# Performance work log

Measured on AMD Instinct MI355X. Metric: run time of the kernel, lower is better.

Reference implementation:

```python
"""Hybrid decoder trunk: DEPTH layers of a Griffin-style parallel-branch hybrid block.

Each layer:
  h = RMSNorm(x)
  z = h @ W_in   (single combined projection; columns partitioned among all branches and the branch gates)
  branch A: chunked causal gMLP spatial gating (chunks of 128, 4 channel groups, lower-triangular 128x128 W_s)
  branch B: conv(4) -> RG-LRU (block-diagonal gates, a_t = sigmoid(L)^(8 r_t)) times GeLU gate branch
  branch C: sliding-window (128) GQA with QK-norm, partial rotary (first 16 of 64 dims, theta 5e5), per-head sinks
  branch D: 4-head cross-attention into 256 memory tokens (QK-norm, no rotary)
  each branch -> D_MODEL via its block of W_branch; merged as sum_b sigmoid(gate_b(h)) * p_b; then W_out; residual add
  x = x + W2 relu(W1 RMSNorm(x))^2   (squared-ReLU MLP, hidden 4*D_MODEL)

Inputs: x (BATCH, SEQ, D_MODEL), mem (BATCH, 256, D_MODEL), per-layer weights stacked on a leading DEPTH axis.
Output: (BATCH, SEQ, D_MODEL).
"""
import jax, jax.numpy as jnp
from jax import lax
import numpy as np

D_MODEL = 1024
BATCH = 2
SEQ = 8192
DEPTH = 4

N_MEM = 256
EPS = 1e-6
N_BRANCH = 4
BRANCH_W = D_MODEL // 2
GM_W = BRANCH_W
GM_GROUPS = 4
GM_CHUNK = 128
LRU_W = BRANCH_W
LRU_BLOCKS = 8
LRU_CONV = 4
LRU_C = 8.0
HEAD_DIM = 64
SWA_HEADS = BRANCH_W // HEAD_DIM
SWA_KV = 2
WINDOW = 128
ROPE_THETA = 500000.0
ROT_DIM = HEAD_DIM // 4
XA_HEADS = 4
XA_DIM = BRANCH_W // XA_HEADS
D_FF = 4 * D_MODEL

IN_SIZES = [2 * GM_W, 2 * LRU_W, SWA_HEADS * HEAD_DIM, SWA_KV * HEAD_DIM, SWA_KV * HEAD_DIM,
            XA_HEADS * XA_DIM, N_BRANCH * D_MODEL]
D_IN = sum(IN_SIZES)
IN_SPLITS = [int(v) for v in np.cumsum(IN_SIZES)[:-1]]


def rmsnorm(x, g):
    xf = x.astype(jnp.float32)
    y = xf * lax.rsqrt(jnp.mean(xf * xf, axis=-1, keepdims=True) + EPS)
    return (y * g.astype(jnp.float32)).astype(x.dtype)


def rope_tables(seq):
    pos = jnp.arange(seq, dtype=jnp.float32)
    inv = ROPE_THETA ** (-jnp.arange(0, ROT_DIM, 2, dtype=jnp.float32) / ROT_DIM)
    ang = pos[:, None] * inv[None, :]
    return jnp.cos(ang), jnp.sin(ang)


def partial_rope(x, cos, sin):
    xf = x.astype(jnp.float32)
    half = ROT_DIM // 2
    x1, x2, xp = xf[..., :half], xf[..., half:ROT_DIM], xf[..., ROT_DIM:]
    c = cos[None, :, None, :]
    s = sin[None, :, None, :]
    out = jnp.concatenate([x1 * c - x2 * s, x2 * c + x1 * s, xp], axis=-1)
    return out.astype(x.dtype)


def gmlp_branch(z, v_gain, ws, bs):
    B, S, _ = z.shape
    z = jax.nn.gelu(z)
    u, v = jnp.split(z, 2, axis=-1)
    v = rmsnorm(v, v_gain)
    nc = S // GM_CHUNK
    v = v.reshape(B, nc, GM_CHUNK, GM_GROUPS, GM_W // GM_GROUPS)
    causal = jnp.tril(jnp.ones((GM_CHUNK, GM_CHUNK), dtype=bool))
    w = jnp.where(causal[None], ws, jnp.zeros_like(ws))
    s = jnp.einsum('gts,bnsgc->bntgc', w, v) + bs.T[:, :, None]
    return u * s.reshape(B, S, GM_W)


def rglru_branch(z, conv_w, conv_b, wr, br, wi, bi, lam):
    B, S, _ = z.shape
    xb, gb = jnp.split(z, 2, axis=-1)
    xp = jnp.pad(xb, ((0, 0), (LRU_CONV - 1, 0), (0, 0)))
    xc = conv_b + xp[:, 0:S] * conv_w[0]
    for k in range(1, LRU_CONV):
        xc = xc + xp[:, k:k + S] * conv_w[k]
    xh = xc.reshape(B, S, LRU_BLOCKS, LRU_W // LRU_BLOCKS)
    r_gate = jax.nn.sigmoid(jnp.einsum('bshi,hij->bshj', xh, wr).reshape(B, S, LRU_W) + br)
    i_gate = jax.nn.sigmoid(jnp.einsum('bshi,hij->bshj', xh, wi).reshape(B, S, LRU_W) + bi)
    log_a = -LRU_C * r_gate.astype(jnp.float32) * jax.nn.softplus(-lam.astype(jnp.float32))
    a = jnp.exp(log_a)
    mult = jnp.sqrt(-jnp.expm1(2.0 * log_a))
    b_in = xc.astype(jnp.float32) * i_gate.astype(jnp.float32) * mult

    def combine(lhs, rhs):
        a1, b1 = lhs
        a2, b2 = rhs
        return a1 * a2, a2 * b1 + b2

    _, h = lax.associative_scan(combine, (a, b_in), axis=1)
    return jax.nn.gelu(gb) * h.astype(gb.dtype)


def swa_branch(q, k, v, q_gain, k_gain, sinks, cos, sin):
    B, S, _ = q.shape
    G = SWA_HEADS // SWA_KV
    nb = S // WINDOW
    q = partial_rope(rmsnorm(q.reshape(B, S, SWA_HEADS, HEAD_DIM), q_gain), cos, sin)
    k = partial_rope(rmsnorm(k.reshape(B, S, SWA_KV, HEAD_DIM), k_gain), cos, sin)
    v = v.reshape(B, S, SWA_KV, HEAD_DIM)
    qb = q.reshape(B, nb, WINDOW, SWA_KV, G, HEAD_DIM)
    kb = k.reshape(B, nb, WINDOW, SWA_KV, HEAD_DIM)
    vb = v.reshape(B, nb, WINDOW, SWA_KV, HEAD_DIM)
    pad = ((0, 0), (1, 0), (0, 0), (0, 0), (0, 0))
    kk = jnp.concatenate([jnp.pad(kb, pad)[:, :-1], kb], axis=2)
    vv = jnp.concatenate([jnp.pad(vb, pad)[:, :-1], vb], axis=2)
    scores = jnp.einsum('bnikgd,bnjkd->bnkgij', qb, kk).astype(jnp.float32) * (HEAD_DIM ** -0.5)
    qi = jnp.arange(WINDOW)[:, None]
    kj = jnp.arange(2 * WINDOW)[None, :]
    diff = qi + WINDOW - kj
    band = (diff >= 0) & (diff < WINDOW)
    first_ok = (jnp.arange(nb)[:, None, None] > 0) | (kj[None] >= WINDOW)
    valid = band[None] & first_ok
    scores = jnp.where(valid[None, :, None, None], scores, -jnp.inf)
    sink = sinks.astype(jnp.float32).reshape(SWA_KV, G)[None, None, :, :, None, None]
    m = jnp.maximum(jnp.max(scores, axis=-1, keepdims=True), sink)
    p = jnp.exp(scores - m)
    p = p / (jnp.sum(p, axis=-1, keepdims=True) + jnp.exp(sink - m))
    o = jnp.einsum('bnkgij,bnjkd->bnikgd', p.astype(vv.dtype), vv)
    return o.reshape(B, S, SWA_HEADS * HEAD_DIM)


def cross_branch(q, mem_n, w_kv, q_gain, k_gain):
    B, S, _ = q.shape
    M = mem_n.shape[1]
    q = rmsnorm(q.reshape(B, S, XA_HEADS, XA_DIM), q_gain)
    k, v = jnp.split(mem_n @ w_kv, 2, axis=-1)
    k = rmsnorm(k.reshape(B, M, XA_HEADS, XA_DIM), k_gain)
    v = v.reshape(B, M, XA_HEADS, XA_DIM)
    s = jnp.einsum('bshd,bmhd->bhsm', q, k).astype(jnp.float32) * (XA_DIM ** -0.5)
    p = jax.nn.softmax(s, axis=-1)
    o = jnp.einsum('bhsm,bmhd->bshd', p.astype(v.dtype), v)
    return o.reshape(B, S, XA_HEADS * XA_DIM)


def setup_inputs(seed: int = 0) -> dict:
    key = jax.random.key(seed)
    ks = jax.random.split(key, 32)
    f32 = jnp.float32
    nrm = lambda k, shape, scale: jax.random.normal(k, shape, f32) * scale
    gain = lambda k, shape: 1.0 + 0.01 * jax.random.normal(k, shape, f32)
    L = DEPTH
    a_c = jax.random.uniform(ks[12], (L, LRU_W), f32, 0.9, 0.999)
    a0 = a_c ** (1.0 / LRU_C)
    lam = jnp.log(a0) - jnp.log1p(-a0)
    return {
        "x": nrm(ks[0], (BATCH, SEQ, D_MODEL), 1.0),
        "mem": nrm(ks[1], (BATCH, N_MEM, D_MODEL), 1.0),
        "norm_mix": gain(ks[2], (L, D_MODEL)),
        "norm_mem": gain(ks[3], (L, D_MODEL)),
        "norm_mlp": gain(ks[4], (L, D_MODEL)),
        "w_in": nrm(ks[5], (L, D_MODEL, D_IN), D_MODEL ** -0.5),
        "b_gate": nrm(ks[6], (L, N_BRANCH, D_MODEL), 0.01),
        "gm_v_gain": gain(ks[7], (L, GM_W)),
        "gm_ws": nrm(ks[8], (L, GM_GROUPS, GM_CHUNK, GM_CHUNK), GM_CHUNK ** -0.5),
        "gm_bs": gain(ks[9], (L, GM_GROUPS, GM_CHUNK)),
        "lru_conv_w": nrm(ks[10], (L, LRU_CONV, LRU_W), LRU_CONV ** -0.5),
        "lru_conv_b": nrm(ks[11], (L, LRU_W), 0.01),
        "lru_wr": nrm(ks[13], (L, LRU_BLOCKS, LRU_W // LRU_BLOCKS, LRU_W // LRU_BLOCKS), (LRU_W // LRU_BLOCKS) ** -0.5),
        "lru_br": nrm(ks[14], (L, LRU_W), 0.01),
        "lru_wi": nrm(ks[15], (L, LRU_BLOCKS, LRU_W // LRU_BLOCKS, LRU_W // LRU_BLOCKS), (LRU_W // LRU_BLOCKS) ** -0.5),
        "lru_bi": nrm(ks[16], (L, LRU_W), 0.01),
        "lru_lambda": lam,
        "swa_q_gain": gain(ks[17], (L, HEAD_DIM)),
        "swa_k_gain": gain(ks[18], (L, HEAD_DIM)),
        "swa_sinks": nrm(ks[19], (L, SWA_HEADS), 0.5),
        "w_mem_kv": nrm(ks[20], (L, D_MODEL, 2 * XA_HEADS * XA_DIM), D_MODEL ** -0.5),
        "xa_q_gain": gain(ks[21], (L, XA_DIM)),
        "xa_k_gain": gain(ks[22], (L, XA_DIM)),
        "w_branch": nrm(ks[23], (L, N_BRANCH, BRANCH_W, D_MODEL), BRANCH_W ** -0.5),
        "w_out": nrm(ks[24], (L, D_MODEL, D_MODEL), D_MODEL ** -0.5),
        "w_ff1": nrm(ks[25], (L, D_MODEL, D_FF), D_MODEL ** -0.5),
        "w_ff2": nrm(ks[26], (L, D_FF, D_MODEL), D_FF ** -0.5),
    }


def reference(x, mem, norm_mix, norm_mem, norm_mlp, w_in, b_gate, gm_v_gain, gm_ws, gm_bs,
              lru_conv_w, lru_conv_b, lru_wr, lru_br, lru_wi, lru_bi, lru_lambda,
              swa_q_gain, swa_k_gain, swa_sinks, w_mem_kv, xa_q_gain, xa_k_gain,
              w_branch, w_out, w_ff1, w_ff2):
    B, S, D = x.shape
    cos, sin = rope_tables(S)
    for l in range(DEPTH):
        h = rmsnorm(x, norm_mix[l])
        z = h @ w_in[l]
        z_gm, z_lru, q_s, k_s, v_s, q_x, z_gate = jnp.split(z, IN_SPLITS, axis=-1)
        mem_n = rmsnorm(mem, norm_mem[l])
        o_gm = gmlp_branch(z_gm, gm_v_gain[l], gm_ws[l], gm_bs[l])
        o_lru = rglru_branch(z_lru, lru_conv_w[l], lru_conv_b[l], lru_wr[l], lru_br[l],
                             lru_wi[l], lru_bi[l], lru_lambda[l])
        o_swa = swa_branch(q_s, k_s, v_s, swa_q_gain[l], swa_k_gain[l], swa_sinks[l], cos, sin)
        o_xa = cross_branch(q_x, mem_n, w_mem_kv[l], xa_q_gain[l], xa_k_gain[l])
        o = jnp.stack([o_gm, o_lru, o_swa, o_xa], axis=2)
        p = jnp.einsum('bsnc,ncd->bsnd', o, w_branch[l])
        g = jax.nn.sigmoid(z_gate.reshape(B, S, N_BRANCH, D) + b_gate[l])
        x = x + jnp.sum(g * p, axis=2) @ w_out[l]
        h = rmsnorm(x, norm_mlp[l])
        x = x + jnp.square(jax.nn.relu(h @ w_ff1[l])) @ w_ff2[l]
    return x
```

## Files before the change

kernel.hip:

```cpp
#include <hip/hip_runtime.h>
#include <hip/hip_cooperative_groups.h>
#include <cstdio>
#include <cstdint>
namespace cg = cooperative_groups;

#define LAS __attribute__((address_space(3)))
#define GAS __attribute__((address_space(1)))
typedef unsigned short bf16_t;
typedef short bf16x8 __attribute__((ext_vector_type(8)));
typedef float f32x4 __attribute__((ext_vector_type(4)));
typedef unsigned u32x4 __attribute__((ext_vector_type(4)));
typedef unsigned u32x2 __attribute__((ext_vector_type(2)));

constexpr int M = 16384, D = 1024, DIN = 7424, NZA = 3328, NZG = 4096, FF = 4096, DEPTH = 4, NO = 2048;
constexpr float EPS = 1e-6f;
constexpr size_t MiB = 1u << 20;
constexpr size_t WS_CTL = 0, CTL_ZERO_BYTES = 64 * 1024;
constexpr size_t WS_WIN = 2 * MiB, WS_WBR = 17 * MiB, WS_WOUT = 21 * MiB, WS_WFF1 = 23 * MiB, WS_WFF2 = 31 * MiB, WS_WKV = 39 * MiB;
constexpr size_t WS_MEMN = 47 * MiB, WS_MEMKV = 48 * MiB, WS_SSQ = 52 * MiB, WS_CARRY = 53 * MiB, WS_XB = 54 * MiB;
constexpr size_t WS_ZA = 86 * MiB, WS_S = 86 * MiB, WS_MB = 150 * MiB, WS_ZG = 190 * MiB, WS_O = 318 * MiB, WS_LY = 382 * MiB, WS_LP = 414 * MiB, WS_MEMK = 446 * MiB, WS_MEMVT = 448 * MiB, WS_SPL = 450 * MiB, WS_AGG = 451 * MiB, WS_INC = 453 * MiB, WS_END = 455 * MiB;
static_assert(WS_ZA + (size_t)M * NZA * 2 <= WS_ZG && WS_MB + (size_t)M * D * 2 <= WS_ZG && WS_WIN + (size_t)DIN * D * 2 <= WS_WBR, "ws map");

constexpr int LDS_BYTES = 147456, MISC_OFF = LDS_BYTES - 256;

__device__ __forceinline__ float bf2f(bf16_t h) { return __uint_as_float((unsigned)h << 16); }
__device__ __forceinline__ unsigned f2bf(float f) { unsigned u = __float_as_uint(f); return (u + 0x7fffu + ((u >> 16) & 1u)) >> 16; }
__device__ __forceinline__ unsigned pk2(float lo, float hi) { return f2bf(lo) | (f2bf(hi) << 16); }
__device__ __forceinline__ unsigned cvt_pk_bf16(float lo, float hi) { unsigned r; asm volatile("v_cvt_pk_bf16_f32 %0, %1, %2" : "=v"(r) : "v"(lo), "v"(hi)); return r; }
#define UNPACK8(VV, f, o) do { (f)[(o) + 0] = __uint_as_float((VV)[0] << 16); (f)[(o) + 1] = __uint_as_float((VV)[0] & 0xffff0000u); (f)[(o) + 2] = __uint_as_float((VV)[1] << 16); (f)[(o) + 3] = __uint_as_float((VV)[1] & 0xffff0000u); \
    (f)[(o) + 4] = __uint_as_float((VV)[2] << 16); (f)[(o) + 5] = __uint_as_float((VV)[2] & 0xffff0000u); (f)[(o) + 6] = __uint_as_float((VV)[3] << 16); (f)[(o) + 7] = __uint_as_float((VV)[3] & 0xffff0000u); } while (0)
#define PACK8(f, o) ((u32x4){pk2((f)[(o) + 0], (f)[(o) + 1]), pk2((f)[(o) + 2], (f)[(o) + 3]), pk2((f)[(o) + 4], (f)[(o) + 5]), pk2((f)[(o) + 6], (f)[(o) + 7])})
__device__ __forceinline__ float gelu_t(float x) { const float u = 0.7978845608028654f * (x + 0.044715f * x * x * x); return x * __builtin_amdgcn_rcpf(1.f + __expf(-2.f * u)); }
__device__ __forceinline__ float sigmoid_f(float x) { return __builtin_amdgcn_rcpf(1.f + __expf(-x)); }
__device__ __forceinline__ float row_rstd(const float* ssq, int row) {
    const f32x4* p = (const f32x4*)(ssq + (size_t)row * 16);
    const f32x4 a = p[0], b = p[1], c = p[2], d = p[3];
    const float s = (((a.x + a.y) + (a.z + a.w)) + ((b.x + b.y) + (b.z + b.w))) + (((c.x + c.y) + (c.z + c.w)) + ((d.x + d.y) + (d.z + d.w)));
    return rsqrtf(s * (1.f / 1024.f) + EPS);
}
#define LDS_WAIT() asm volatile("s_waitcnt lgkmcnt(0)" ::: "memory")
__device__ __forceinline__ int opaque_tid() { int t = threadIdx.x; asm volatile("" : "+v"(t)); return t; }

namespace pg8 {
constexpr int BM = 256, BK = 64, HALF = 128, HTB = HALF * BK * 2, STAGE_BYTES = 8 * HTB, NXCD = 8, WGM = 8;
__host__ __device__ __forceinline__ int lds_byte(int r, int c) { const int st = (r >> 4) * 2 + (c >> 5), rr = r & 15, cc = c & 31, ob = rr * 64 + cc * 2; return st * 1024 + (ob ^ (((ob >> 9) & 1) << 5)); }
__host__ __device__ __forceinline__ void stage_rc(int b, int& R, int& C) { const int st = b / 1024, sb = b % 1024, swz = sb ^ (((sb >> 9) & 1) << 5); R = (st >> 1) * 16 + swz / 64; C = (st & 1) * 32 + (swz % 64) / 2; }
__host__ __device__ __forceinline__ int perm32(int rho) { const int n = rho >> 4, i = rho & 15; return 8 * (i >> 2) + 4 * n + (i & 3); }

struct Unit { int pm, pn, b; };
struct Gemm { const bf16_t* A; const bf16_t* Bt; };

struct SchedStd {
    int nM, nN, nwg, G, c; size_t as, bs;
    __device__ void init(int M_, int N_, int G_, int c_, int lda, int ldb) { nM = M_ / BM; nN = N_ / BM; nwg = nM * nN; G = G_; c = c_; as = (size_t)BM * lda * 2; bs = (size_t)BM * ldb * 2; }
    __device__ bool tile(long L, Unit& u) const {
        if (L >= nwg) return false;
        int wgid = (int)L; { const int q = nwg / NXCD, r = nwg % NXCD, xcd = wgid % NXCD, off = wgid / NXCD; wgid = (xcd < r ? xcd * (q + 1) : r * (q + 1) + (xcd - r) * q) + off; }
        const int nig = WGM * nN, gid = wgid / nig, fm = gid * WGM, gsz = (nM - fm) < WGM ? (nM - fm) : WGM;
        u.pm = fm + ((wgid % nig) % gsz); u.pn = (wgid % nig) / gsz; u.b = 0; return true;
    }
    __device__ bool next(int i, Unit& u) const { return tile((long)i * G + c, u); }
    __device__ size_t aoff(const Unit& u) const { return (size_t)u.pm * as; }
    __device__ size_t boff(const Unit& u) const { return (size_t)u.pn * bs; }
};
struct SchedMerge {
    SchedStd t;
    __device__ bool next(int i, Unit& u) const { if (!t.tile((long)(i >> 2) * t.G + t.c, u)) return false; u.b = i & 3; return true; }
    __device__ size_t aoff(const Unit& u) const { return (size_t)u.pm * t.as + (size_t)u.b * 1024; }
    __device__ size_t boff(const Unit& u) const { return (size_t)u.pn * t.bs + (size_t)u.b * 1024; }
};
struct SchedKV {
    int c;
    __device__ bool next(int i, Unit& u) const { if (i > 0 || c >= 32) return false; u.b = c >> 3; u.pm = (c & 7) >> 2; u.pn = c & 3; return true; }
    __device__ size_t aoff(const Unit& u) const { return (size_t)u.pm * 256 * 1024 * 2; }
    __device__ size_t boff(const Unit& u) const { return ((size_t)u.b * 1024 + (size_t)u.pn * 256) * 1024 * 2; }
};

struct EpiZ {
    static constexpr bool PERM = true, KEEPS = false;
    bf16_t* za; bf16_t* zg; const float* ssq; const float* bgate;
    __device__ __forceinline__ void operator()(const f32x4 (&acc)[2][2][4][2], const Unit& u, int wr, int wc, int fr, int fq) const {
        const int row0 = u.pm * BM + wr * 64 + fr, pn = u.pn;
        bf16_t* base; int ldc, colt, mode;
        if (pn < 13) { base = za; ldc = NZA; colt = pn * 256; mode = (pn < 4 || pn == 6 || pn == 7) ? 1 : 0; }
        else { base = zg; ldc = NZG; colt = (pn - 13) * 256; mode = 2; }
        const int col0 = colt + wc * 32 + 8 * fq;
        f32x4 bv[2][2];
#pragma unroll
        for (int bj = 0; bj < 2; ++bj)
#pragma unroll
            for (int n = 0; n < 2; ++n) bv[bj][n] = (mode == 2) ? *(const f32x4*)(bgate + col0 + bj * HALF + 4 * n) : (f32x4){0.f, 0.f, 0.f, 0.f};
#pragma unroll
        for (int ai = 0; ai < 2; ++ai) {
            float rsm[4];
#pragma unroll
            for (int m = 0; m < 4; ++m) rsm[m] = row_rstd(ssq, row0 + ai * HALF + m * 16);
            asm volatile("" ::: "memory");
#pragma unroll
            for (int m = 0; m < 4; ++m) {
                const int row = row0 + ai * HALF + m * 16; const float rs = rsm[m];
                bf16_t* rowp = base + (size_t)row * ldc + col0;
#pragma unroll
                for (int bj = 0; bj < 2; ++bj) {
                    f32x4 v0 = acc[ai][bj][m][0] * rs, v1 = acc[ai][bj][m][1] * rs;
                    if (mode == 1) {
#pragma unroll
                        for (int e = 0; e < 4; ++e) { v0[e] = gelu_t(v0[e]); v1[e] = gelu_t(v1[e]); }
                    } else if (mode == 2) {
                        v0 = v0 + bv[bj][0]; v1 = v1 + bv[bj][1];
#pragma unroll
                        for (int e = 0; e < 4; ++e) { v0[e] = sigmoid_f(v0[e]); v1[e] = sigmoid_f(v1[e]); }
                    }
                    u32x4 w; w.x = cvt_pk_bf16(v0[0], v0[1]); w.y = cvt_pk_bf16(v0[2], v0[3]); w.z = cvt_pk_bf16(v1[0], v1[1]); w.w = cvt_pk_bf16(v1[2], v1[3]);
                    *(u32x4*)(rowp + bj * HALF) = w;
                }
            }
            asm volatile("" ::: "memory");
        }
    }
};
struct EpiFF1 {
    static constexpr bool PERM = true, KEEPS = false;
    bf16_t* f; const float* ssq;
    __device__ __forceinline__ void operator()(const f32x4 (&acc)[2][2][4][2], const Unit& u, int wr, int wc, int fr, int fq) const {
        const int row0 = u.pm * BM + wr * 64 + fr, col0 = u.pn * BM + wc * 32 + 8 * fq;
#pragma unroll
        for (int ai = 0; ai < 2; ++ai) {
            float rsm[4];
#pragma unroll
            for (int m = 0; m < 4; ++m) rsm[m] = row_rstd(ssq, row0 + ai * HALF + m * 16);
            asm volatile("" ::: "memory");
#pragma unroll
            for (int m = 0; m < 4; ++m) {
                const int row = row0 + ai * HALF + m * 16; const float rs = rsm[m];
                bf16_t* rowp = f + (size_t)row * FF + col0;
#pragma unroll
                for (int bj = 0; bj < 2; ++bj) {
                    f32x4 v0 = acc[ai][bj][m][0] * rs, v1 = acc[ai][bj][m][1] * rs;
#pragma unroll
                    for (int e = 0; e < 4; ++e) { const float a = fmaxf(v0[e], 0.f), b = fmaxf(v1[e], 0.f); v0[e] = a * a; v1[e] = b * b; }
                    u32x4 w; w.x = cvt_pk_bf16(v0[0], v0[1]); w.y = cvt_pk_bf16(v0[2], v0[3]); w.z = cvt_pk_bf16(v1[0], v1[1]); w.w = cvt_pk_bf16(v1[2], v1[3]);
                    *(u32x4*)(rowp + bj * HALF) = w;
                }
            }
            asm volatile("" ::: "memory");
        }
    }
};
// ... 223 lines not shown
        __builtin_amdgcn_s_waitcnt(0);
        unsigned nloc = b.st[0], nx = b.st[1];
        const unsigned bxcc = xb_xcc_id();
        if (nloc == 0u) { xcd_barrier_complete(bar, bxcc, nloc, nx); b.st[0] = nloc; b.st[1] = nx; }
        const unsigned old = xb_add(&bar[XB_XSUB(bxcc)], 1u);
        const unsigned gen = old / nloc;
        if (old + 1u == (gen + 1u) * nloc) {
            __builtin_amdgcn_fence(__ATOMIC_RELEASE, "agent");
            asm volatile("s_waitcnt vmcnt(0)" ::: "memory");
            const unsigned og = xb_add(&bar[XB_TOP], 1u);
            const unsigned tg = og / nx;
            if (og + 1u == (tg + 1u) * nx) xb_add(&bar[XB_TOPGEN], 1u);
            else XB_SPIN(xb_ld(&bar[XB_TOPGEN]) == tg, bar);
            __builtin_amdgcn_fence(__ATOMIC_ACQUIRE, "agent");
            xb_add(&bar[XB_XGEN(bxcc)], 1u);
            asm volatile("s_waitcnt vmcnt(0)" ::: "memory");
        } else {
            XB_SPIN(xb_ld(&bar[XB_XGEN(bxcc)]) == gen, bar);
            __builtin_amdgcn_fence(__ATOMIC_ACQUIRE, "agent");
            asm volatile("s_waitcnt vmcnt(0)" ::: "memory");
        }
    }
    __syncthreads();
}

struct Args { const float* in[27]; float* out; unsigned char* ws; };
enum { I_X = 0, I_MEM, I_NMIX, I_NMEM, I_NMLP, I_WIN, I_BGATE, I_GMVG, I_GMWS, I_GMBS, I_CONVW, I_CONVB, I_WR, I_BR, I_WI, I_BI, I_LAM, I_SQG, I_SKG, I_SINK, I_WKV, I_XQG, I_XKG, I_WBR, I_WOUT, I_WFF1, I_WFF2 };
struct Ctx {
    const float* const* in; float* x;
    bf16_t *wt_in, *wt_br, *wt_out, *wt_ff1, *wt_ff2, *wt_kv, *memn, *memkv, *xb, *za, *zg, *mb, *o;
    float *ssq, *carryA, *carryH, *S, *ly, *lp;
    bf16_t *memK, *memVt;
    float* spl;
    unsigned long long *agg, *inc;
};

__device__ __forceinline__ void transpose_item(const float* W, int N, bf16_t* WT, int ldk, int koff, const float* gain, LAS float* scr, int item, int lane) {
    const int nblk = N / 32, kb = item / nblk, nb = item % nblk, k0 = 64 * kb, n0 = 32 * nb;
#pragma unroll 8
    for (int i = 0; i < 32; ++i) { const int kk = 2 * i + (lane >> 5); float v = W[(size_t)(k0 + kk) * N + n0 + (lane & 31)]; if (gain) v *= gain[k0 + kk]; scr[kk * 33 + (lane & 31)] = v; }
    LDS_WAIT(); asm volatile("" ::: "memory");
    const int c = lane & 7;
#pragma unroll
    for (int j = 0; j < 4; ++j) { const int n = (lane >> 3) + 8 * j; const LAS float* s = scr + (8 * c) * 33 + n;
        u32x4 o; o.x = pk2(s[0 * 33], s[1 * 33]); o.y = pk2(s[2 * 33], s[3 * 33]); o.z = pk2(s[4 * 33], s[5 * 33]); o.w = pk2(s[6 * 33], s[7 * 33]);
        *(u32x4*)(WT + (size_t)(n0 + n) * ldk + koff + k0 + 8 * c) = o; }
    LDS_WAIT(); asm volatile("" ::: "memory");
}
__device__ __forceinline__ float wave_sum(float v) {
#pragma unroll
    for (int o = 1; o < 64; o <<= 1) v += __shfl_xor(v, o);
    return v;
}
__device__ __forceinline__ void conv_w(const Ctx& C, int which, int l, int item, LAS float* scr, int lane) {
    if (which == 0) transpose_item(C.in[I_WIN] + (size_t)l * D * DIN, DIN, C.wt_in, D, 0, C.in[I_NMIX] + l * D, scr, item, lane);
    else if (which == 1) { const int b = item >> 8; transpose_item(C.in[I_WBR] + (size_t)(l * 4 + b) * 512 * D, D, C.wt_br, 2048, b * 512, nullptr, scr, item & 255, lane); }
    else if (which == 2) transpose_item(C.in[I_WOUT] + (size_t)l * D * D, D, C.wt_out, D, 0, nullptr, scr, item, lane);
    else if (which == 3) transpose_item(C.in[I_WFF1] + (size_t)l * D * FF, FF, C.wt_ff1, D, 0, C.in[I_NMLP] + l * D, scr, item, lane);
    else if (which == 4) transpose_item(C.in[I_WFF2] + (size_t)l * FF * D, D, C.wt_ff2, FF, 0, nullptr, scr, item, lane);
    else transpose_item(C.in[I_WKV] + (size_t)l * D * D, D, C.wt_kv + (size_t)l * D * D, D, 0, C.in[I_NMEM] + l * D, scr, item, lane);
}
constexpr int IT_WIN = 16 * 232, IT_WBR = 1024, IT_WOUT = 512, IT_WFF1 = 2048, IT_WFF2 = 2048, IT_WKV = 512;

#ifndef REP_SWA
#define REP_SWA 1
#endif
// ... 473 lines not shown
            for (int e = 0; e < 4; ++e) { const int kj = (ws2 + kk) * 16 + 4 * fq + e, dd = kj - qi; const bool valid = (dd >= 1) && (dd <= 128) && ((nb > 0) || (kj >= 128));
                const float sv = valid ? acc[kk][e] : -INFINITY; acc[kk][e] = sv; mx = fmaxf(mx, sv); }
        mx = fmaxf(mx, __shfl_xor(mx, 16)); mx = fmaxf(mx, __shfl_xor(mx, 32));
        float lsum = 0.f;
#pragma unroll
        for (int kk = 0; kk < 10; ++kk)
#pragma unroll
            for (int e = 0; e < 4; ++e) { const float pv = __expf(acc[kk][e] - mx); acc[kk][e] = pv; lsum += pv; }
        lsum += __shfl_xor(lsum, 16); lsum += __shfl_xor(lsum, 32);
        lsum += __expf(sink - mx);
        const float inv = 1.f / lsum;
        bf16x8 pf[5];
#pragma unroll
        for (int j = 0; j < 5; ++j) { u32x4 wv; wv[0] = cvt_pk_bf16(acc[2 * j][0], acc[2 * j][1]); wv[1] = cvt_pk_bf16(acc[2 * j][2], acc[2 * j][3]); wv[2] = cvt_pk_bf16(acc[2 * j + 1][0], acc[2 * j + 1][1]); wv[3] = cvt_pk_bf16(acc[2 * j + 1][2], acc[2 * j + 1][3]); pf[j] = __builtin_bit_cast(bf16x8, wv); }
        bf16_t* op = C.o + row * NO + 1024 + h * 64 + 4 * fq;
#pragma unroll
        for (int db = 0; db < 4; ++db) {
            f32x4 o = (f32x4){0.f, 0.f, 0.f, 0.f};
#pragma unroll
            for (int j = 0; j < 5; ++j) { const bf16x8 vf = *(const LAS bf16x8*)(Vt + (db * 16 + fr) * 272 + (ws2 + 2 * j) * 16 + 8 * fq); o = MFMA16(vf, pf[j], o); }
            *(u32x2*)(op + db * 16) = (u32x2){cvt_pk_bf16(o[0] * inv, o[1] * inv), cvt_pk_bf16(o[2] * inv, o[3] * inv)};
        }
    }
    __syncthreads();
}

__device__ __forceinline__ void gm_item_mfma(LAS unsigned char* lds, const Ctx& C, int l, int tile, int g) {
    const int tid = opaque_tid(), lane = tid & 63, w = __builtin_amdgcn_readfirstlane(tid >> 6), fr = lane & 15, fq = lane >> 4;
    LAS bf16_t* Wl = (LAS bf16_t*)lds;
    LAS bf16_t* vT = Wl + 128 * 144;
    LAS float* rsv = (LAS float*)(vT + 128 * 144);
    const int row0 = tile * 128;
    {
        const int tok = tid >> 2, sub = tid & 3;
        const u32x4* vp = (const u32x4*)(C.za + (size_t)(row0 + tok) * NZA + 512 + sub * 128);
        float ss = 0.f;
#pragma unroll
        for (int i = 0; i < 16; ++i) { float f[8]; const u32x4 wv = vp[i]; UNPACK8(wv, f, 0);
#pragma unroll
            for (int e = 0; e < 8; ++e) ss += f[e] * f[e]; }
        ss += __shfl_xor(ss, 1); ss += __shfl_xor(ss, 2);
        if (sub == 0) rsv[tok] = rsqrtf(ss * (1.f / 512.f) + EPS);
        const u32x4* gp = (const u32x4*)(C.za + (size_t)(row0 + tok) * NZA + 512 + g * 128 + sub * 32);
#pragma unroll
        for (int i = 0; i < 4; ++i) { const u32x4 wv = gp[i];
#pragma unroll
            for (int e = 0; e < 4; ++e) { vT[(sub * 32 + 8 * i + 2 * e) * 144 + tok] = (bf16_t)(wv[e] & 0xffffu); vT[(sub * 32 + 8 * i + 2 * e + 1) * 144 + tok] = (bf16_t)(wv[e] >> 16); } }
    }
    __syncthreads();
    {
        const int t = tid >> 2, s0 = (tid & 3) * 32;
        const f32x4* wp = (const f32x4*)(C.in[I_GMWS] + ((size_t)(l * 4 + g) * 128 + t) * 128 + s0);
#pragma unroll
        for (int i = 0; i < 4; ++i) { const f32x4 a = wp[2 * i], b2 = wp[2 * i + 1]; float f[8] = {a[0], a[1], a[2], a[3], b2[0], b2[1], b2[2], b2[3]};
#pragma unroll
            for (int e = 0; e < 8; ++e) { const int sidx = s0 + 8 * i + e; f[e] = (sidx <= t) ? f[e] * rsv[sidx] : 0.f; }
            *(LAS u32x4*)(Wl + t * 144 + s0 + 8 * i) = PACK8(f, 0); }
    }
    __syncthreads();
    {
        const int nks = (w + 2) >> 1;
        f32x4 acc[8];
#pragma unroll
        for (int cb = 0; cb < 8; ++cb) acc[cb] = (f32x4){0.f, 0.f, 0.f, 0.f};
        for (int ks = 0; ks < nks; ++ks) {
            const bf16x8 wf = *(const LAS bf16x8*)(Wl + (16 * w + fr) * 144 + 32 * ks + 8 * fq);
#pragma unroll
            for (int cb = 0; cb < 8; ++cb) { const bf16x8 vf = *(const LAS bf16x8*)(vT + (cb * 16 + fr) * 144 + 32 * ks + 8 * fq); acc[cb] = MFMA16(wf, vf, acc[cb]); }
        }
        const float* bs = C.in[I_GMBS] + (size_t)(l * 4 + g) * 128 + 16 * w + 4 * fq;
        const float* vg = C.in[I_GMVG] + l * 512 + g * 128;
#pragma unroll
        for (int cb = 0; cb < 8; ++cb) { const int c = cb * 16 + fr; const float gn = vg[c];
#pragma unroll
            for (int e = 0; e < 4; ++e) { const size_t r = (size_t)(row0 + 16 * w + 4 * fq + e);
                const float u = bf2f(C.za[r * NZA + g * 128 + c]);
                C.o[r * NO + g * 128 + c] = (bf16_t)f2bf(u * (gn * acc[cb][e] + bs[e])); } }
    }
    __syncthreads();
}

__device__ __forceinline__ void lru_item_mfma(LAS unsigned char* lds, const Ctx& C, int l, int tile, int hb) {
    const int tid = opaque_tid(), lane = tid & 63, w = __builtin_amdgcn_readfirstlane(tid >> 6), fr = lane & 15, fq = lane >> 4;
    LAS bf16_t* xcb = (LAS bf16_t*)lds;
    LAS bf16_t* wrT = xcb + 128 * 80;
    LAS bf16_t* wiT = wrT + 64 * 80;
    LAS float* xcf = (LAS float*)(lds + 40960);
    LAS float* aa = xcf + 8192;
    LAS float* bb = aa + 8192;
    LAS float* segA = bb + 8192;
    LAS float* segH = segA + 512;
    const int nb = tile & 63, row0 = tile * 128;
    {
        const int t = tid >> 2, c0 = (tid & 3) * 16, ch = hb * 64 + c0;
        float acc[16];
#pragma unroll
        for (int i = 0; i < 16; ++i) acc[i] = C.in[I_CONVB][l * 512 + ch + i];
#pragma unroll
        for (int k = 0; k < 4; ++k) {
            const int tt = t - 3 + k;
            if (nb * 128 + tt >= 0) {
                const u32x4* xp = (const u32x4*)(C.za + (size_t)(row0 + tt) * NZA + 1024 + ch);
                float f[16]; const u32x4 w0 = xp[0], w1 = xp[1]; UNPACK8(w0, f, 0); UNPACK8(w1, f, 8);
                const float* cw = C.in[I_CONVW] + (size_t)(l * 4 + k) * 512 + ch;
#pragma unroll
                for (int i = 0; i < 16; ++i) acc[i] += cw[i] * f[i];
            }
        }
#pragma unroll
        for (int i = 0; i < 4; ++i) *(LAS f32x4*)(xcf + t * 64 + c0 + 4 * i) = (f32x4){acc[4 * i], acc[4 * i + 1], acc[4 * i + 2], acc[4 * i + 3]};
        *(LAS u32x4*)(xcb + t * 80 + c0) = PACK8(acc, 0); *(LAS u32x4*)(xcb + t * 80 + c0 + 8) = PACK8(acc, 8);
        const int wi_ = tid >> 3, j0 = (tid & 7) * 8;
        const f32x4* wrp = (const f32x4*)(C.in[I_WR] + (size_t)(l * 8 + hb) * 4096 + wi_ * 64 + j0); const f32x4* wip = (const f32x4*)(C.in[I_WI] + (size_t)(l * 8 + hb) * 4096 + wi_ * 64 + j0);
        const f32x4 r0 = wrp[0], r1 = wrp[1], q0 = wip[0], q1 = wip[1];
#pragma unroll
        for (int e = 0; e < 4; ++e) { wrT[(j0 + e) * 80 + wi_] = (bf16_t)f2bf(r0[e]); wrT[(j0 + 4 + e) * 80 + wi_] = (bf16_t)f2bf(r1[e]); wiT[(j0 + e) * 80 + wi_] = (bf16_t)f2bf(q0[e]); wiT[(j0 + 4 + e) * 80 + wi_] = (bf16_t)f2bf(q1[e]); }
    }
    __syncthreads();
    {
        bf16x8 xf[2];
#pragma unroll
        for (int ks = 0; ks < 2; ++ks) xf[ks] = *(const LAS bf16x8*)(xcb + (16 * w + fr) * 80 + 32 * ks + 8 * fq);
#pragma unroll
        for (int jb = 0; jb < 4; ++jb) {
            f32x4 ar = (f32x4){0.f, 0.f, 0.f, 0.f}, ai = (f32x4){0.f, 0.f, 0.f, 0.f};
#pragma unroll
            for (int ks = 0; ks < 2; ++ks) { const bf16x8 wf = *(const LAS bf16x8*)(wrT + (jb * 16 + fr) * 80 + 32 * ks + 8 * fq); ar = MFMA16(xf[ks], wf, ar);
                const bf16x8 wf2 = *(const LAS bf16x8*)(wiT + (jb * 16 + fr) * 80 + 32 * ks + 8 * fq); ai = MFMA16(xf[ks], wf2, ai); }
            const int j = jb * 16 + fr, chj = l * 512 + hb * 64 + j;
            const float br = C.in[I_BR][chj], bi = C.in[I_BI][chj], sp8 = -8.f * C.spl[chj];
#pragma unroll
            for (int e = 0; e < 4; ++e) { const int t = 16 * w + 4 * fq + e;
                const float r = sigmoid_f(ar[e] + br), ig = sigmoid_f(ai[e] + bi);
                const float a = __expf(r * sp8); const float mult = __builtin_amdgcn_sqrtf(fmaxf(1.f - a * a, 0.f));
                aa[t * 64 + j] = a; bb[t * 64 + j] = xcf[t * 64 + j] * ig * mult; }
        }
    }
    __syncthreads();
    const int j = tid & 63, sg = tid >> 6;
    {
        float hh = 0.f, P = 1.f;
#pragma unroll 4
        for (int k = 0; k < 16; ++k) { const int t = sg * 16 + k; const float a = aa[t * 64 + j]; hh = a * hh + bb[t * 64 + j]; P *= a; aa[t * 64 + j] = P; bb[t * 64 + j] = hh; }
        segA[sg * 64 + j] = P; segH[sg * 64 + j] = hh;
    }
    __syncthreads();
    LAS float* cin = segH + 512;
    float Hc = 0.f, Pc = 1.f;
    for (int s2 = 0; s2 < sg; ++s2) { const float a = segA[s2 * 64 + j]; Hc = a * Hc + segH[s2 * 64 + j]; Pc *= a; }
    const int chj = hb * 64 + j, bt = tile >> 6;
    const size_t wbase = (size_t)l * 128 * 512 + chj;
    if (sg == 7) {
        const float At = Pc * segA[7 * 64 + j], Hl = segA[7 * 64 + j] * Hc + segH[7 * 64 + j];
        __hip_atomic_store(C.agg + wbase + (size_t)tile * 512, ((unsigned long long)__float_as_uint(Hl) << 32) | (unsigned long long)(__float_as_uint(At) | 1u), __ATOMIC_RELAXED, __HIP_MEMORY_SCOPE_AGENT);
    }
    if (sg == 0) {
        const int r0 = nb & ~15;
        unsigned long long wv[16]; unsigned spins = 0;
        for (;;) {
            bool ok = true;
#pragma unroll
            for (int i = 0; i < 16; ++i) {
                const int n = r0 - 1 + i; const bool need = (i == 0) ? (r0 > 0) : (n < nb);
                const unsigned long long* pw = (i == 0 ? C.inc : C.agg) + wbase + (size_t)(bt * 64 + (need ? n : 0)) * 512;
                wv[i] = need ? __hip_atomic_load(pw, __ATOMIC_RELAXED, __HIP_MEMORY_SCOPE_AGENT) : 1ull;
                ok = ok && (wv[i] != 0ull);
            }
            if (ok || ++spins > (1u << 20)) break;
            __builtin_amdgcn_s_sleep(2);
        }
        float Hin = (r0 > 0) ? __uint_as_float((unsigned)(wv[0] >> 32)) : 0.f;
#pragma unroll
        for (int i = 1; i < 16; ++i) if (r0 - 1 + i < nb) Hin = __uint_as_float((unsigned)wv[i]) * Hin + __uint_as_float((unsigned)(wv[i] >> 32));
        cin[j] = Hin;
    }
    __syncthreads();
    {
        const float Hs = Hc + Pc * cin[j];
        float hl = 0.f;
#pragma unroll 4
        for (int k = 0; k < 16; ++k) { const int t = sg * 16 + k; hl = bb[t * 64 + j] + aa[t * 64 + j] * Hs;
            const float G = bf2f(C.za[(size_t)(row0 + t) * NZA + 1536 + chj]);
            C.o[(size_t)(row0 + t) * NO + 512 + chj] = (bf16_t)f2bf(G * hl); }
        if (sg == 7) __hip_atomic_store(C.inc + wbase + (size_t)tile * 512, ((unsigned long long)__float_as_uint(hl) << 32) | 1ull, __ATOMIC_RELAXED, __HIP_MEMORY_SCOPE_AGENT);
    }
    __syncthreads();
}

__device__ __forceinline__ void fix_item(const Ctx& C, int tile, int half) {
    const int c = opaque_tid(), b = tile >> 6, nb = tile & 63, row0 = tile * 128 + half * 64;
    float H = 0.f;
    for (int jn = 0; jn < nb; ++jn) { const size_t idx = (size_t)(b * 64 + jn) * 512 + c; H = C.carryA[idx] * H + C.carryH[idx]; }
    for (int t = 0; t < 64; ++t) { const size_t r = (size_t)(row0 + t); C.o[r * NO + 512 + c] = (bf16_t)f2bf(C.ly[r * 512 + c] + C.lp[r * 512 + c] * H); }
}

__global__ void __launch_bounds__(512, 2) fwd_megakernel(Args args) {
    extern __shared__ __attribute__((aligned(16))) unsigned char lds_raw[];
    LAS unsigned char* lds = (LAS unsigned char*)lds_raw;
    volatile LAS unsigned* MISC = (volatile LAS unsigned*)(lds + MISC_OFF);
    const int tid = threadIdx.x, lane = tid & 63, wave = __builtin_amdgcn_readfirstlane(tid >> 6);
    const int G = gridDim.x, bx = blockIdx.x;
    unsigned char* ws = args.ws;
    Ctx C;
    C.in = args.in; C.x = args.out;
    C.wt_in = (bf16_t*)(ws + WS_WIN); C.wt_br = (bf16_t*)(ws + WS_WBR); C.wt_out = (bf16_t*)(ws + WS_WOUT); C.wt_ff1 = (bf16_t*)(ws + WS_WFF1); C.wt_ff2 = (bf16_t*)(ws + WS_WFF2); C.wt_kv = (bf16_t*)(ws + WS_WKV);
    C.memn = (bf16_t*)(ws + WS_MEMN); C.memkv = (bf16_t*)(ws + WS_MEMKV); C.xb = (bf16_t*)(ws + WS_XB); C.za = (bf16_t*)(ws + WS_ZA); C.zg = (bf16_t*)(ws + WS_ZG); C.mb = (bf16_t*)(ws + WS_MB); C.o = (bf16_t*)(ws + WS_O);
    C.ssq = (float*)(ws + WS_SSQ); C.carryA = (float*)(ws + WS_CARRY); C.carryH = C.carryA + 128 * 512; C.S = (float*)(ws + WS_S); C.ly = (float*)(ws + WS_LY); C.lp = (float*)(ws + WS_LP); C.memK = (bf16_t*)(ws + WS_MEMK); C.memVt = (bf16_t*)(ws + WS_MEMVT); C.spl = (float*)(ws + WS_SPL); C.agg = (unsigned long long*)(ws + WS_AGG); C.inc = (unsigned long long*)(ws + WS_INC);

    if (tid < 64) MISC[tid] = 0u;
    __syncthreads();
    XcdBarrier bar = xcd_barrier_post((unsigned*)(ws + WS_CTL), MISC + 8);
    const int gw = bx * 8 + wave, NGW = G * 8;
    LAS float* scr = (LAS float*)(lds + wave * 16384);

    for (int it = gw; it < IT_WIN + 4 * IT_WKV; it += NGW) {
        if (it < IT_WIN) conv_w(C, 0, 0, it, scr, lane);
        else { const int r = it - IT_WIN; conv_w(C, 5, r / IT_WKV, r % IT_WKV, scr, lane); }
    }
    for (int m = gw; m < M + 512; m += NGW) {
        if (m < M) {
            const f32x4* xr = (const f32x4*)(C.in[I_X] + (size_t)m * D) + lane; f32x4 v[4]; float s = 0.f;
#pragma unroll
            for (int jj = 0; jj < 4; ++jj) { v[jj] = xr[64 * jj]; s += (v[jj].x * v[jj].x + v[jj].y * v[jj].y) + (v[jj].z * v[jj].z + v[jj].w * v[jj].w); }
            s = wave_sum(s);
            f32x4* xo = (f32x4*)(C.x + (size_t)m * D) + lane; u32x2* bo = (u32x2*)(C.xb + (size_t)m * D) + lane;
#pragma unroll
            for (int jj = 0; jj < 4; ++jj) { xo[64 * jj] = v[jj]; bo[64 * jj] = (u32x2){pk2(v[jj].x, v[jj].y), pk2(v[jj].z, v[jj].w)}; }
            if (lane < 16) C.ssq[(size_t)m * 16 + lane] = (lane == 0) ? s : 0.f;
        } else {
            const int r = m - M;
            const f32x4* xr = (const f32x4*)(C.in[I_MEM] + (size_t)r * D) + lane; f32x4 v[4]; float s = 0.f;
#pragma unroll
            for (int jj = 0; jj < 4; ++jj) { v[jj] = xr[64 * jj]; s += (v[jj].x * v[jj].x + v[jj].y * v[jj].y) + (v[jj].z * v[jj].z + v[jj].w * v[jj].w); }
            s = wave_sum(s); const float rs = rsqrtf(s * (1.f / 1024.f) + EPS);
            u32x2* bo = (u32x2*)(C.memn + (size_t)r * D) + lane;
#pragma unroll
            for (int jj = 0; jj < 4; ++jj) bo[64 * jj] = (u32x2){pk2(v[jj].x * rs, v[jj].y * rs), pk2(v[jj].z * rs, v[jj].w * rs)};
        }
    }
    { const int gt = bx * 512 + tid; if (gt < DEPTH * 512) C.spl[gt] = log1pf(expf(-C.in[I_LAM][gt])); }
    { u32x4* zp = (u32x4*)(ws + WS_AGG); for (int i = bx * 512 + tid; i < (int)((WS_END - WS_AGG) / 16); i += G * 512) zp[i] = (u32x4){0u, 0u, 0u, 0u}; }
    __syncthreads();
    if (args.ws == nullptr) cg::this_grid().sync();
    xcd_barrier(bar);

    for (int l = 0; l < DEPTH; ++l) {
        if (l == 0 && bx >= 64 && bx < 96) {
            pg8::Gemm g{C.memn, C.wt_kv}; pg8::SchedKV S{bx - 64}; pg8::EpiKV E{C.memkv};
            pg8::gemm_phase<pg8::EpiKV, pg8::SchedKV, true, D, D, D>(lds, g, S, E);
        }
        {
#ifndef SKIP_G1
            pg8::Gemm g{C.xb, C.wt_in}; pg8::SchedStd S; S.init(M, DIN, G, bx, D, D);
            pg8::EpiZ E{C.za, C.zg, C.ssq, C.in[I_BGATE] + (size_t)l * 4 * D};
            for (int rep = 0; rep < REP_G1; ++rep) pg8::gemm_phase<pg8::EpiZ, pg8::SchedStd, true, D, D, D>(lds, g, S, E);
#endif

        }
        const int cfirst = (l == 0) ? 96 : 64;
        if (G == 256 && bx >= cfirst) {
            const int lane_c = opaque_tid() & 63;
            const int cw = (bx - cfirst) * 8 + wave, NCW = (G - cfirst) * 8;
            for (int it = cw; it < IT_WBR + IT_WOUT + IT_WFF1 + IT_WFF2; it += NCW) {
                int r = it;
                if (r < IT_WBR) { conv_w(C, 1, l, r, scr, lane_c); continue; } r -= IT_WBR;
                if (r < IT_WOUT) { conv_w(C, 2, l, r, scr, lane_c); continue; } r -= IT_WOUT;
                if (r < IT_WFF1) { conv_w(C, 3, l, r, scr, lane_c); continue; } r -= IT_WFF1;
                conv_w(C, 4, l, r, scr, lane_c);
            }
        }
        xcd_barrier(bar);
        {
            if (l == 0) { kvprep_phase(C, gw, NGW, opaque_tid() & 63); xcd_barrier(bar); }
            for (int rmix = 0; rmix < REP_MIX; ++rmix) {
#if USE_MFMA_SWA
            for (int rep = 0; rep < REP_SWA; ++rep) for (int it = bx; it < 256; it += G) swa_item_mfma(lds, C, l, it >> 1, it & 1);
#else
            for (int it = bx; it < 1024; it += G) swa_item(lds, C, l, it >> 3, it & 7);
#endif
#if USE_MFMA_XA
            for (int rep = 0; rep < REP_XA; ++rep) for (int it = bx; it < 256; it += G) xa_pair_mfma(lds, C, l, it);
#else
            for (int it = bx; it < 512; it += G) xa_item(lds, C, l, it >> 2, it & 3);
#endif
#if USE_MFMA_GM
            for (int rep = 0; rep < REP_GM; ++rep) for (int it = bx; it < 512; it += G) gm_item_mfma(lds, C, l, it >> 2, it & 3);
#else
// ... 85 lines not shown
```

Measured before the change: 3.872 ms.

## Fuse gMLP v-norm sums into Z epilogue and pre-transpose RG-LRU gate weights

The Z GEMM epilogue now accumulates per-row sum of squares for the gMLP v half (column tiles 2-3) into a small buffer, so the gMLP phase no longer re-reads 512 bf16 columns per token to compute the RMS. RG-LRU gate weights are converted to transposed bf16 once at startup and copied into LDS with vector loads. The gMLP weight loads are issued before the barrier, the MFMA operands are swapped for contiguous epilogue stores, and the LRU scan keeps a, b and the gate in registers. This adds epilogue work and shuffles to the large GEMM and uses more registers in the scan.

```diff
diff --git a/kernel.hip b/kernel.hip
--- a/kernel.hip
+++ b/kernel.hip
@@ -18,7 +18,7 @@
 constexpr size_t WS_CTL = 0, CTL_ZERO_BYTES = 64 * 1024;
 constexpr size_t WS_WIN = 2 * MiB, WS_WBR = 17 * MiB, WS_WOUT = 21 * MiB, WS_WFF1 = 23 * MiB, WS_WFF2 = 31 * MiB, WS_WKV = 39 * MiB;
 constexpr size_t WS_MEMN = 47 * MiB, WS_MEMKV = 48 * MiB, WS_SSQ = 52 * MiB, WS_CARRY = 53 * MiB, WS_XB = 54 * MiB;
-constexpr size_t WS_ZA = 86 * MiB, WS_S = 86 * MiB, WS_MB = 150 * MiB, WS_ZG = 190 * MiB, WS_O = 318 * MiB, WS_LY = 382 * MiB, WS_LP = 414 * MiB, WS_MEMK = 446 * MiB, WS_MEMVT = 448 * MiB, WS_SPL = 450 * MiB, WS_AGG = 451 * MiB, WS_INC = 453 * MiB, WS_END = 455 * MiB;
+constexpr size_t WS_ZA = 86 * MiB, WS_S = 86 * MiB, WS_MB = 150 * MiB, WS_ZG = 190 * MiB, WS_O = 318 * MiB, WS_LY = 382 * MiB, WS_LP = 414 * MiB, WS_MEMK = 446 * MiB, WS_MEMVT = 448 * MiB, WS_SPL = 450 * MiB, WS_AGG = 451 * MiB, WS_INC = 453 * MiB, WS_SSV = 455 * MiB, WS_WGT = 456 * MiB, WS_END = 457 * MiB;
 static_assert(WS_ZA + (size_t)M * NZA * 2 <= WS_ZG && WS_MB + (size_t)M * D * 2 <= WS_ZG && WS_WIN + (size_t)DIN * D * 2 <= WS_WBR, "ws map");
 
 constexpr int LDS_BYTES = 147456, MISC_OFF = LDS_BYTES - 256;
@@ -78,7 +78,7 @@
 
 struct EpiZ {
     static constexpr bool PERM = true, KEEPS = false;
-    bf16_t* za; bf16_t* zg; const float* ssq; const float* bgate;
+    bf16_t* za; bf16_t* zg; const float* ssq; const float* bgate; float* ssv;
     __device__ __forceinline__ void operator()(const f32x4 (&acc)[2][2][4][2], const Unit& u, int wr, int wc, int fr, int fq) const {
         const int row0 = u.pm * BM + wr * 64 + fr, pn = u.pn;
         bf16_t* base; int ldc, colt, mode;
@@ -98,7 +98,7 @@
             asm volatile("" ::: "memory");
 #pragma unroll
             for (int m = 0; m < 4; ++m) {
-                const int row = row0 + ai * HALF + m * 16; const float rs = rsm[m];
+                const int row = row0 + ai * HALF + m * 16; const float rs = rsm[m]; float vss = 0.f;
                 bf16_t* rowp = base + (size_t)row * ldc + col0;
 #pragma unroll
                 for (int bj = 0; bj < 2; ++bj) {
@@ -113,7 +113,9 @@
                     }
                     u32x4 w; w.x = cvt_pk_bf16(v0[0], v0[1]); w.y = cvt_pk_bf16(v0[2], v0[3]); w.z = cvt_pk_bf16(v1[0], v1[1]); w.w = cvt_pk_bf16(v1[2], v1[3]);
                     *(u32x4*)(rowp + bj * HALF) = w;
+                    vss += (v0[0] * v0[0] + v0[1] * v0[1]) + (v0[2] * v0[2] + v0[3] * v0[3]) + (v1[0] * v1[0] + v1[1] * v1[1]) + (v1[2] * v1[2] + v1[3] * v1[3]);
                 }
+                if (pn == 2 || pn == 3) { vss += __shfl_xor(vss, 16); vss += __shfl_xor(vss, 32); if (fq == 0) ssv[(size_t)row * 8 + (pn - 2) * 4 + wc] = vss; }
             }
             asm volatile("" ::: "memory");
         }
@@ -403,6 +405,8 @@
     float *ssq, *carryA, *carryH, *S, *ly, *lp;
     bf16_t *memK, *memVt;
     float* spl;
+    float* ssv;
+    bf16_t* wgT;
     unsigned long long *agg, *inc;
 };
 
@@ -942,30 +946,27 @@
     LAS float* rsv = (LAS float*)(vT + 128 * 144);
     const int row0 = tile * 128;
     {
+        if (tid < 128) { const f32x4* pp = (const f32x4*)(C.ssv + (size_t)(row0 + tid) * 8); const f32x4 a = pp[0], b2 = pp[1];
+            rsv[tid] = rsqrtf((((a[0] + a[1]) + (a[2] + a[3])) + ((b2[0] + b2[1]) + (b2[2] + b2[3]))) * (1.f / 512.f) + EPS); }
         const int tok = tid >> 2, sub = tid & 3;
-        const u32x4* vp = (const u32x4*)(C.za + (size_t)(row0 + tok) * NZA + 512 + sub * 128);
-        float ss = 0.f;
-#pragma unroll
-        for (int i = 0; i < 16; ++i) { float f[8]; const u32x4 wv = vp[i]; UNPACK8(wv, f, 0);
-#pragma unroll
-            for (int e = 0; e < 8; ++e) ss += f[e] * f[e]; }
-        ss += __shfl_xor(ss, 1); ss += __shfl_xor(ss, 2);
-        if (sub == 0) rsv[tok] = rsqrtf(ss * (1.f / 512.f) + EPS);
         const u32x4* gp = (const u32x4*)(C.za + (size_t)(row0 + tok) * NZA + 512 + g * 128 + sub * 32);
 #pragma unroll
         for (int i = 0; i < 4; ++i) { const u32x4 wv = gp[i];
 #pragma unroll
             for (int e = 0; e < 4; ++e) { vT[(sub * 32 + 8 * i + 2 * e) * 144 + tok] = (bf16_t)(wv[e] & 0xffffu); vT[(sub * 32 + 8 * i + 2 * e + 1) * 144 + tok] = (bf16_t)(wv[e] >> 16); } }
     }
-    __syncthreads();
-    {
-        const int t = tid >> 2, s0 = (tid & 3) * 32;
-        const f32x4* wp = (const f32x4*)(C.in[I_GMWS] + ((size_t)(l * 4 + g) * 128 + t) * 128 + s0);
-#pragma unroll
-        for (int i = 0; i < 4; ++i) { const f32x4 a = wp[2 * i], b2 = wp[2 * i + 1]; float f[8] = {a[0], a[1], a[2], a[3], b2[0], b2[1], b2[2], b2[3]};
-#pragma unroll
-            for (int e = 0; e < 8; ++e) { const int sidx = s0 + 8 * i + e; f[e] = (sidx <= t) ? f[e] * rsv[sidx] : 0.f; }
-            *(LAS u32x4*)(Wl + t * 144 + s0 + 8 * i) = PACK8(f, 0); }
+    const int t_ = tid >> 2, s0 = (tid & 3) * 32;
+    f32x4 wreg[8];
+    { const f32x4* wp = (const f32x4*)(C.in[I_GMWS] + ((size_t)(l * 4 + g) * 128 + t_) * 128 + s0);
+#pragma unroll
+      for (int i = 0; i < 8; ++i) wreg[i] = wp[i]; }
+    __syncthreads();
+    {
+#pragma unroll
+        for (int i = 0; i < 4; ++i) { const f32x4 a = wreg[2 * i], b2 = wreg[2 * i + 1]; float f[8] = {a[0], a[1], a[2], a[3], b2[0], b2[1], b2[2], b2[3]};
+#pragma unroll
+            for (int e = 0; e < 8; ++e) { const int sidx = s0 + 8 * i + e; f[e] = (sidx <= t_) ? f[e] * rsv[sidx] : 0.f; }
+            *(LAS u32x4*)(Wl + t_ * 144 + s0 + 8 * i) = PACK8(f, 0); }
     }
     __syncthreads();
     {
@@ -976,16 +977,16 @@
         for (int ks = 0; ks < nks; ++ks) {
             const bf16x8 wf = *(const LAS bf16x8*)(Wl + (16 * w + fr) * 144 + 32 * ks + 8 * fq);
 #pragma unroll
-            for (int cb = 0; cb < 8; ++cb) { const bf16x8 vf = *(const LAS bf16x8*)(vT + (cb * 16 + fr) * 144 + 32 * ks + 8 * fq); acc[cb] = MFMA16(wf, vf, acc[cb]); }
-        }
-        const float* bs = C.in[I_GMBS] + (size_t)(l * 4 + g) * 128 + 16 * w + 4 * fq;
-        const float* vg = C.in[I_GMVG] + l * 512 + g * 128;
-#pragma unroll
-        for (int cb = 0; cb < 8; ++cb) { const int c = cb * 16 + fr; const float gn = vg[c];
-#pragma unroll
-            for (int e = 0; e < 4; ++e) { const size_t r = (size_t)(row0 + 16 * w + 4 * fq + e);
-                const float u = bf2f(C.za[r * NZA + g * 128 + c]);
-                C.o[r * NO + g * 128 + c] = (bf16_t)f2bf(u * (gn * acc[cb][e] + bs[e])); } }
+            for (int cb = 0; cb < 8; ++cb) { const bf16x8 vf = *(const LAS bf16x8*)(vT + (cb * 16 + fr) * 144 + 32 * ks + 8 * fq); acc[cb] = MFMA16(vf, wf, acc[cb]); }
+        }
+        const int t = 16 * w + fr; const size_t r = (size_t)(row0 + t);
+        const float bsv = C.in[I_GMBS][(size_t)(l * 4 + g) * 128 + t];
+        const float* vg = C.in[I_GMVG] + l * 512 + g * 128 + 4 * fq;
+        const bf16_t* up = C.za + r * NZA + g * 128 + 4 * fq; bf16_t* op = C.o + r * NO + g * 128 + 4 * fq;
+#pragma unroll
+        for (int cb = 0; cb < 8; ++cb) { const f32x4 gn = *(const f32x4*)(vg + cb * 16); const u32x2 uw = *(const u32x2*)(up + cb * 16);
+            const float u0 = __uint_as_float(uw[0] << 16), u1 = __uint_as_float(uw[0] & 0xffff0000u), u2 = __uint_as_float(uw[1] << 16), u3 = __uint_as_float(uw[1] & 0xffff0000u);
+            *(u32x2*)(op + cb * 16) = (u32x2){cvt_pk_bf16(u0 * (gn[0] * acc[cb][0] + bsv), u1 * (gn[1] * acc[cb][1] + bsv)), cvt_pk_bf16(u2 * (gn[2] * acc[cb][2] + bsv), u3 * (gn[3] * acc[cb][3] + bsv))}; }
     }
     __syncthreads();
 }
@@ -1020,11 +1021,9 @@
 #pragma unroll
         for (int i = 0; i < 4; ++i) *(LAS f32x4*)(xcf + t * 64 + c0 + 4 * i) = (f32x4){acc[4 * i], acc[4 * i + 1], acc[4 * i + 2], acc[4 * i + 3]};
         *(LAS u32x4*)(xcb + t * 80 + c0) = PACK8(acc, 0); *(LAS u32x4*)(xcb + t * 80 + c0 + 8) = PACK8(acc, 8);
-        const int wi_ = tid >> 3, j0 = (tid & 7) * 8;
-        const f32x4* wrp = (const f32x4*)(C.in[I_WR] + (size_t)(l * 8 + hb) * 4096 + wi_ * 64 + j0); const f32x4* wip = (const f32x4*)(C.in[I_WI] + (size_t)(l * 8 + hb) * 4096 + wi_ * 64 + j0);
-        const f32x4 r0 = wrp[0], r1 = wrp[1], q0 = wip[0], q1 = wip[1];
-#pragma unroll
-        for (int e = 0; e < 4; ++e) { wrT[(j0 + e) * 80 + wi_] = (bf16_t)f2bf(r0[e]); wrT[(j0 + 4 + e) * 80 + wi_] = (bf16_t)f2bf(r1[e]); wiT[(j0 + e) * 80 + wi_] = (bf16_t)f2bf(q0[e]); wiT[(j0 + 4 + e) * 80 + wi_] = (bf16_t)f2bf(q1[e]); }
+        const u32x4* wsrc = (const u32x4*)(C.wgT + (size_t)(l * 8 + hb) * 2 * 4096);
+#pragma unroll
+        for (int i = 0; i < 2; ++i) { const int c = i * 512 + tid; *(LAS u32x4*)(wrT + (c >> 3) * 80 + (c & 7) * 8) = wsrc[c]; }
     }
     __syncthreads();
     {
@@ -1048,10 +1047,15 @@
     }
     __syncthreads();
     const int j = tid & 63, sg = tid >> 6;
-    {
+    float av[16], bv[16], Gv[16];
+    {
+#pragma unroll
+        for (int k = 0; k < 16; ++k) { av[k] = aa[(sg * 16 + k) * 64 + j]; bv[k] = bb[(sg * 16 + k) * 64 + j]; }
+#pragma unroll
+        for (int k = 0; k < 16; ++k) Gv[k] = bf2f(C.za[(size_t)(row0 + sg * 16 + k) * NZA + 1536 + hb * 64 + j]);
         float hh = 0.f, P = 1.f;
-#pragma unroll 4
-        for (int k = 0; k < 16; ++k) { const int t = sg * 16 + k; const float a = aa[t * 64 + j]; hh = a * hh + bb[t * 64 + j]; P *= a; aa[t * 64 + j] = P; bb[t * 64 + j] = hh; }
+#pragma unroll
+        for (int k = 0; k < 16; ++k) { hh = av[k] * hh + bv[k]; P *= av[k]; av[k] = P; bv[k] = hh; }
         segA[sg * 64 + j] = P; segH[sg * 64 + j] = hh;
     }
     __syncthreads();
@@ -1088,10 +1092,9 @@
     {
         const float Hs = Hc + Pc * cin[j];
         float hl = 0.f;
-#pragma unroll 4
-        for (int k = 0; k < 16; ++k) { const int t = sg * 16 + k; hl = bb[t * 64 + j] + aa[t * 64 + j] * Hs;
-            const float G = bf2f(C.za[(size_t)(row0 + t) * NZA + 1536 + chj]);
-            C.o[(size_t)(row0 + t) * NO + 512 + chj] = (bf16_t)f2bf(G * hl); }
+#pragma unroll
+        for (int k = 0; k < 16; ++k) { const int t = sg * 16 + k; hl = bv[k] + av[k] * Hs;
+            C.o[(size_t)(row0 + t) * NO + 512 + chj] = (bf16_t)f2bf(Gv[k] * hl); }
         if (sg == 7) __hip_atomic_store(C.inc + wbase + (size_t)tile * 512, ((unsigned long long)__float_as_uint(hl) << 32) | 1ull, __ATOMIC_RELAXED, __HIP_MEMORY_SCOPE_AGENT);
     }
     __syncthreads();
@@ -1115,7 +1118,7 @@
     C.in = args.in; C.x = args.out;
     C.wt_in = (bf16_t*)(ws + WS_WIN); C.wt_br = (bf16_t*)(ws + WS_WBR); C.wt_out = (bf16_t*)(ws + WS_WOUT); C.wt_ff1 = (bf16_t*)(ws + WS_WFF1); C.wt_ff2 = (bf16_t*)(ws + WS_WFF2); C.wt_kv = (bf16_t*)(ws + WS_WKV);
     C.memn = (bf16_t*)(ws + WS_MEMN); C.memkv = (bf16_t*)(ws + WS_MEMKV); C.xb = (bf16_t*)(ws + WS_XB); C.za = (bf16_t*)(ws + WS_ZA); C.zg = (bf16_t*)(ws + WS_ZG); C.mb = (bf16_t*)(ws + WS_MB); C.o = (bf16_t*)(ws + WS_O);
-    C.ssq = (float*)(ws + WS_SSQ); C.carryA = (float*)(ws + WS_CARRY); C.carryH = C.carryA + 128 * 512; C.S = (float*)(ws + WS_S); C.ly = (float*)(ws + WS_LY); C.lp = (float*)(ws + WS_LP); C.memK = (bf16_t*)(ws + WS_MEMK); C.memVt = (bf16_t*)(ws + WS_MEMVT); C.spl = (float*)(ws + WS_SPL); C.agg = (unsigned long long*)(ws + WS_AGG); C.inc = (unsigned long long*)(ws + WS_INC);
+    C.ssq = (float*)(ws + WS_SSQ); C.carryA = (float*)(ws + WS_CARRY); C.carryH = C.carryA + 128 * 512; C.S = (float*)(ws + WS_S); C.ly = (float*)(ws + WS_LY); C.lp = (float*)(ws + WS_LP); C.memK = (bf16_t*)(ws + WS_MEMK); C.memVt = (bf16_t*)(ws + WS_MEMVT); C.spl = (float*)(ws + WS_SPL); C.ssv = (float*)(ws + WS_SSV); C.wgT = (bf16_t*)(ws + WS_WGT); C.agg = (unsigned long long*)(ws + WS_AGG); C.inc = (unsigned long long*)(ws + WS_INC);
 
     if (tid < 64) MISC[tid] = 0u;
     __syncthreads();
@@ -1149,7 +1152,15 @@
         }
     }
     { const int gt = bx * 512 + tid; if (gt < DEPTH * 512) C.spl[gt] = log1pf(expf(-C.in[I_LAM][gt])); }
-    { u32x4* zp = (u32x4*)(ws + WS_AGG); for (int i = bx * 512 + tid; i < (int)((WS_END - WS_AGG) / 16); i += G * 512) zp[i] = (u32x4){0u, 0u, 0u, 0u}; }
+    for (int c = bx * 512 + tid; c < DEPTH * 8 * 2 * 64 * 8; c += G * 512) {
+        const int c8 = c & 7, jj = (c >> 3) & 63, gt2 = (c >> 9) & 1, lh = c >> 10;
+        const float* src = C.in[gt2 ? I_WI : I_WR] + (size_t)lh * 4096 + (size_t)(c8 * 8) * 64 + jj;
+        float f[8];
+#pragma unroll
+        for (int e = 0; e < 8; ++e) f[e] = src[e * 64];
+        *(u32x4*)(C.wgT + (size_t)c * 8) = PACK8(f, 0);
+    }
+    { u32x4* zp = (u32x4*)(ws + WS_AGG); for (int i = bx * 512 + tid; i < (int)((WS_SSV - WS_AGG) / 16); i += G * 512) zp[i] = (u32x4){0u, 0u, 0u, 0u}; }
     __syncthreads();
     if (args.ws == nullptr) cg::this_grid().sync();
     xcd_barrier(bar);
@@ -1162,7 +1173,7 @@
         {
 #ifndef SKIP_G1
             pg8::Gemm g{C.xb, C.wt_in}; pg8::SchedStd S; S.init(M, DIN, G, bx, D, D);
-            pg8::EpiZ E{C.za, C.zg, C.ssq, C.in[I_BGATE] + (size_t)l * 4 * D};
+            pg8::EpiZ E{C.za, C.zg, C.ssq, C.in[I_BGATE] + (size_t)l * 4 * D, C.ssv};
             for (int rep = 0; rep < REP_G1; ++rep) pg8::gemm_phase<pg8::EpiZ, pg8::SchedStd, true, D, D, D>(lds, g, S, E);
 #endif
 
```

Result: faster. 3.789 ms (-2.1%).
